# Kernel tuning notes

Measured on AMD Instinct MI355X. Metric: run time of the kernel, lower is better.

The kernel has to match this reference:

```python
import math
import jax
import jax.numpy as jnp
from jax import lax


D_MODEL = 1024
BATCH = 4
SEQ = 8192
DEPTH = 2

N_META = 16
BLOCK = 128
N_FRONT = BLOCK - N_META
ROPE_THETA = 500000.0
ROT_FRAC_DIV = 4
EPS = 1e-6
NEG_INF = -1e30
D_FF = 2816

DIFF_HEADS = 4
DIFF_HEAD_DIM = 64
DIFF_V_DIM = 2 * DIFF_HEAD_DIM
DIFF_EPS = 1e-5
MLA_HEADS = 4
MLA_NOPE = 128
MLA_ROPE = 64
MLA_V = 128
MLA_Q_RANK = 256
MLA_KV_RANK = 256
SWA_HEADS = 16
SWA_KV_HEADS = 2
SWA_GROUP = SWA_HEADS // SWA_KV_HEADS
SWA_HEAD_DIM = 64
WINDOW = 128

N_EVEN = (DEPTH + 1) // 2
N_ODD = DEPTH // 2

DIFF_QK_COLS = DIFF_HEADS * 2 * DIFF_HEAD_DIM
DIFF_V_COLS = DIFF_HEADS * DIFF_V_DIM
AB_SPLITS = (DIFF_QK_COLS,
             2 * DIFF_QK_COLS,
             2 * DIFF_QK_COLS + DIFF_V_COLS,
             2 * DIFF_QK_COLS + DIFF_V_COLS + MLA_Q_RANK,
             2 * DIFF_QK_COLS + DIFF_V_COLS + MLA_Q_RANK + MLA_KV_RANK)
AB_IN_COLS = AB_SPLITS[-1] + MLA_ROPE
AB_OUT_COLS = DIFF_V_COLS + MLA_HEADS * MLA_V
SWA_Q_COLS = SWA_HEADS * SWA_HEAD_DIM
SWA_KV_COLS = SWA_KV_HEADS * SWA_HEAD_DIM
SWA_IN_COLS = SWA_Q_COLS + 2 * SWA_KV_COLS


def rms_norm(x, g, eps=EPS):
    xf = x.astype(jnp.float32)
    y = xf * lax.rsqrt(jnp.mean(xf * xf, axis=-1, keepdims=True) + eps)
    return (y * g.astype(jnp.float32)).astype(x.dtype)


def rope_tables(pos, rot_dim):
    inv = ROPE_THETA ** (-jnp.arange(0, rot_dim, 2, dtype=jnp.float32) / rot_dim)
    ang = pos.astype(jnp.float32)[:, None] * inv[None, :]
    return jnp.cos(ang), jnp.sin(ang)


def apply_rope(x, cos, sin):
    half = x.shape[-1] // 2
    x1 = x[..., :half].astype(jnp.float32)
    x2 = x[..., half:].astype(jnp.float32)
    return jnp.concatenate([x1 * cos - x2 * sin, x2 * cos + x1 * sin], axis=-1).astype(x.dtype)


def partial_rope(x, cos, sin):
    r = x.shape[-1] // ROT_FRAC_DIV
    return jnp.concatenate([apply_rope(x[..., :r], cos, sin), x[..., r:]], axis=-1)


def swiglu(x, w_gate, w_up, w_down):
    return (jax.nn.silu(x @ w_gate) * (x @ w_up)) @ w_down


def to_blocks(a):
    b, l = a.shape[:2]
    return jnp.moveaxis(a.reshape((b, l // BLOCK, BLOCK) + a.shape[2:]), 1, 0)


def from_blocks(a):
    a = jnp.moveaxis(a, 0, 1)
    return a.reshape((a.shape[0], a.shape[1] * a.shape[2]) + a.shape[3:])


def causal_mask(q_idx, k_idx, k_valid):
    return (k_idx[None, :] <= q_idx[:, None]) & k_valid[None, :]


def diff_attention(q, k, v, lam, k_valid):
    L = q.shape[1]
    idx = jnp.arange(L)
    scale = DIFF_HEAD_DIM ** -0.5

    def block(args):
        qb, qi = args
        s = jnp.einsum('bqhcd,bkhcd->bhcqk', qb, k).astype(jnp.float32) * scale
        m = causal_mask(qi, idx, k_valid)
        p = jax.nn.softmax(jnp.where(m, s, NEG_INF), axis=-1)
        w = p[:, :, 0] - lam * p[:, :, 1]
        return jnp.einsum('bhqk,bkhe->bqhe', w.astype(v.dtype), v)

    return from_blocks(lax.map(block, (to_blocks(q), idx.reshape(-1, BLOCK))))


def mla_attention(qn, qr, kn, kr, v, k_valid):
    L = qn.shape[1]
    idx = jnp.arange(L)
    scale = (MLA_NOPE + MLA_ROPE) ** -0.5

    def block(args):
        qnb, qrb, qi = args
        s = (jnp.einsum('bqhd,bkhd->bhqk', qnb, kn)
             + jnp.einsum('bqhr,bkr->bhqk', qrb, kr)).astype(jnp.float32) * scale
        m = causal_mask(qi, idx, k_valid)
        p = jax.nn.softmax(jnp.where(m, s, NEG_INF), axis=-1)
        return jnp.einsum('bhqk,bkhe->bqhe', p.astype(v.dtype), v)

    return from_blocks(lax.map(block, (to_blocks(qn), to_blocks(qr), idx.reshape(-1, BLOCK))))


def swa_sink_attention(q, k, v, sinks, k_valid):
    L = q.shape[1]
    scale = SWA_HEAD_DIM ** -0.5
    kp = jnp.pad(k, ((0, 0), (BLOCK, 0), (0, 0), (0, 0)))
    vp = jnp.pad(v, ((0, 0), (BLOCK, 0), (0, 0), (0, 0)))
    validp = jnp.pad(k_valid, (BLOCK, 0))
    meta_k = k[:, N_FRONT:BLOCK]
    meta_v = v[:, N_FRONT:BLOCK]
    sink = sinks.reshape(SWA_KV_HEADS, SWA_GROUP)[None, :, :, None, None].astype(jnp.float32)
    band_off = jnp.arange(2 * BLOCK)
    q_off = jnp.arange(BLOCK)

    def block(args):
        qb, n = args
        start = n * BLOCK
        kb = lax.dynamic_slice_in_dim(kp, start, 2 * BLOCK, axis=1)
        vb = lax.dynamic_slice_in_dim(vp, start, 2 * BLOCK, axis=1)
        kvalid = lax.dynamic_slice_in_dim(validp, start, 2 * BLOCK, axis=0)
        q_idx = start + q_off
        k_idx = start - BLOCK + band_off
        keys = jnp.concatenate([meta_k, kb], axis=1)
        vals = jnp.concatenate([meta_v, vb], axis=1)
        s = jnp.einsum('bqhgd,bkhd->bhgqk', qb, keys).astype(jnp.float32) * scale
        dist = q_idx[:, None] - k_idx[None, :]
        is_meta = (k_idx >= N_FRONT) & (k_idx < BLOCK)
        band = kvalid[None, :] & (dist >= 0) & ((dist < WINDOW) | is_meta[None, :])
        extra = jnp.broadcast_to(n >= 2, (BLOCK, N_META))
        mask = jnp.concatenate([extra, band], axis=-1)
        s = jnp.where(mask, s, NEG_INF)
        m = jnp.maximum(jnp.max(s, axis=-1, keepdims=True), sink)
        e = jnp.exp(s - m)
        p = e / (jnp.sum(e, axis=-1, keepdims=True) + jnp.exp(sink - m))
        return jnp.einsum('bhgqk,bkhe->bqhge', p.astype(vals.dtype), vals)

    return from_blocks(lax.map(block, (to_blocks(q), jnp.arange(L // BLOCK))))


def ab_mixer(h, w_in, lq1, lk1, lq2, lk2, subln, q_norm, w_uq, kv_norm, w_ukv, w_out,
             lambda_init, cos_p, sin_p, cos_m, sin_m, k_valid):
    B, L, _ = h.shape
    proj = h @ w_in
    q_a, k_a, v_a, c_q, c_kv, k_r = jnp.split(proj, list(AB_SPLITS), axis=-1)
    q_a = partial_rope(q_a.reshape(B, L, DIFF_HEADS, 2, DIFF_HEAD_DIM), cos_p[:, None, None, :], sin_p[:, None, None, :])
    k_a = partial_rope(k_a.reshape(B, L, DIFF_HEADS, 2, DIFF_HEAD_DIM), cos_p[:, None, None, :], sin_p[:, None, None, :])
    v_a = v_a.reshape(B, L, DIFF_HEADS, DIFF_V_DIM)
    lam = (jnp.exp(jnp.sum(lq1.astype(jnp.float32) * lk1.astype(jnp.float32)))
           - jnp.exp(jnp.sum(lq2.astype(jnp.float32) * lk2.astype(jnp.float32))) + lambda_init)
    o_a = diff_attention(q_a, k_a, v_a, lam, k_valid)
    o_a = (rms_norm(o_a, subln, DIFF_EPS) * (1.0 - lambda_init)).reshape(B, L, DIFF_V_COLS)
    q_b = (rms_norm(c_q, q_norm) @ w_uq).reshape(B, L, MLA_HEADS, MLA_NOPE + MLA_ROPE)
    qn = q_b[..., :MLA_NOPE]
    qr = apply_rope(q_b[..., MLA_NOPE:], cos_m[:, None, :], sin_m[:, None, :])
    kv = (rms_norm(c_kv, kv_norm) @ w_ukv).reshape(B, L, MLA_HEADS, MLA_NOPE + MLA_V)
    kn = kv[..., :MLA_NOPE]
    v_b = kv[..., MLA_NOPE:]
    kr = apply_rope(k_r, cos_m, sin_m)
    o_b = mla_attention(qn, qr, kn, kr, v_b, k_valid).reshape(B, L, MLA_HEADS * MLA_V)
    return jnp.concatenate([o_a, o_b], axis=-1) @ w_out


def swa_mixer(h, w_qkv, b_qkv, sinks, w_out, b_out, cos_p, sin_p, k_valid):
    B, L, _ = h.shape
    proj = h @ w_qkv + b_qkv
    q, k, v = jnp.split(proj, [SWA_Q_COLS, SWA_Q_COLS + SWA_KV_COLS], axis=-1)
    q = partial_rope(q.reshape(B, L, SWA_HEADS, SWA_HEAD_DIM), cos_p[:, None, :], sin_p[:, None, :])
    k = partial_rope(k.reshape(B, L, SWA_KV_HEADS, SWA_HEAD_DIM), cos_p[:, None, :], sin_p[:, None, :])
    v = v.reshape(B, L, SWA_KV_HEADS, SWA_HEAD_DIM)
    q = q.reshape(B, L, SWA_KV_HEADS, SWA_GROUP, SWA_HEAD_DIM)
    o = swa_sink_attention(q, k, v, sinks, k_valid).reshape(B, L, SWA_Q_COLS)
    return o @ w_out + b_out


def setup_inputs(seed: int = 0) -> dict:
    key = jax.random.key(seed)
    ks = iter(jax.random.split(key, 40))

    def nrm(shape, scale):
        return jax.random.normal(next(ks), shape, jnp.float32) * scale

    def gain(shape):
        return 1.0 + nrm(shape, 0.02)

    D, F = D_MODEL, D_FF
    return {
        "x": nrm((BATCH, SEQ, D), 1.0),
        "meta_tokens": nrm((N_META, D), 1.0),
        "ffn1_norm": gain((DEPTH, D)),
        "ffn1_w_gate": nrm((DEPTH, D, F), D ** -0.5),
        "ffn1_w_up": nrm((DEPTH, D, F), D ** -0.5),
        "ffn1_w_down": nrm((DEPTH, F, D), F ** -0.5),
        "mix_norm": gain((DEPTH, D)),
        "ab_w_in": nrm((N_EVEN, D, AB_IN_COLS), D ** -0.5),
        "diff_lambda_q1": nrm((N_EVEN, DIFF_HEAD_DIM), 0.1),
        "diff_lambda_k1": nrm((N_EVEN, DIFF_HEAD_DIM), 0.1),
        "diff_lambda_q2": nrm((N_EVEN, DIFF_HEAD_DIM), 0.1),
        "diff_lambda_k2": nrm((N_EVEN, DIFF_HEAD_DIM), 0.1),
        "diff_subln": gain((N_EVEN, DIFF_V_DIM)),
        "mla_q_norm": gain((N_EVEN, MLA_Q_RANK)),
        "mla_w_uq": nrm((N_EVEN, MLA_Q_RANK, MLA_HEADS * (MLA_NOPE + MLA_ROPE)), MLA_Q_RANK ** -0.5),
        "mla_kv_norm": gain((N_EVEN, MLA_KV_RANK)),
        "mla_w_ukv": nrm((N_EVEN, MLA_KV_RANK, MLA_HEADS * (MLA_NOPE + MLA_V)), MLA_KV_RANK ** -0.5),
        "ab_w_out": nrm((N_EVEN, AB_OUT_COLS, D), AB_OUT_COLS ** -0.5),
        "swa_w_qkv": nrm((N_ODD, D, SWA_IN_COLS), D ** -0.5),
        "swa_b_qkv": nrm((N_ODD, SWA_IN_COLS), 0.02),
        "swa_sinks": nrm((N_ODD, SWA_HEADS), 0.5),
        "swa_w_out": nrm((N_ODD, SWA_Q_COLS, D), SWA_Q_COLS ** -0.5),
        "swa_b_out": nrm((N_ODD, D), 0.02),
        "ffn2_norm": gain((DEPTH, D)),
        "ffn2_w_gate": nrm((DEPTH, D, F), D ** -0.5),
        "ffn2_w_up": nrm((DEPTH, D, F), D ** -0.5),
        "ffn2_w_down": nrm((DEPTH, F, D), F ** -0.5),
        "final_norm": gain((D,)),
    }


def reference(x, meta_tokens, ffn1_norm, ffn1_w_gate, ffn1_w_up, ffn1_w_down, mix_norm,
              ab_w_in, diff_lambda_q1, diff_lambda_k1, diff_lambda_q2, diff_lambda_k2, diff_subln,
              mla_q_norm, mla_w_uq, mla_kv_norm, mla_w_ukv, ab_w_out,
              swa_w_qkv, swa_b_qkv, swa_sinks, swa_w_out, swa_b_out,
              ffn2_norm, ffn2_w_gate, ffn2_w_up, ffn2_w_down, final_norm):
    B = x.shape[0]
    meta = jnp.broadcast_to(meta_tokens[None].astype(x.dtype), (B, N_META, D_MODEL))
    h = jnp.concatenate([jnp.zeros((B, N_FRONT, D_MODEL), x.dtype), meta, x], axis=1)
    L = h.shape[1]
    idx = jnp.arange(L)
    k_valid = idx >= N_FRONT
    pos = jnp.maximum(idx - N_FRONT, 0)
    cos_p, sin_p = rope_tables(pos, DIFF_HEAD_DIM // ROT_FRAC_DIV)
    cos_m, sin_m = rope_tables(pos, MLA_ROPE)
    for l in range(DEPTH):
        h = h + 0.5 * swiglu(rms_norm(h, ffn1_norm[l]), ffn1_w_gate[l], ffn1_w_up[l], ffn1_w_down[l])
        hn = rms_norm(h, mix_norm[l])
        if l % 2 == 0:
            e = l // 2
            lambda_init = 0.8 - 0.6 * math.exp(-0.3 * l)
# ... rest of the reference not shown
```

## Files before the change

kernel.hip:

```cpp
#include <hip/hip_runtime.h>
#include <hip/hip_cooperative_groups.h>
#include <cstdio>
#include <cstdint>
#include <cmath>
namespace cg = cooperative_groups;
#ifndef MK_PER_PHASE
#define MK_PER_PHASE 0
#endif
#ifndef PROBE_MASK
#define PROBE_MASK 0u
#endif
#ifndef PROBE_N
#define PROBE_N 2
#endif
namespace pg8 {
#define PG8_LAS __attribute__((address_space(3)))
typedef unsigned short bf16_t;
typedef short bf16x8 __attribute__((ext_vector_type(8)));
typedef float f32x4 __attribute__((ext_vector_type(4)));
typedef unsigned u32x4 __attribute__((ext_vector_type(4)));
constexpr int BM = 256, BK = 64, HALF = 128, HTB = HALF * BK * 2  , STAGE_BYTES = 8 * HTB, NXCD = 8, WGM = 8;

__host__ __device__ __forceinline__ int lds_byte(int r, int c) { const int st = (r >> 4) * 2 + (c >> 5), rr = r & 15, cc = c & 31, ob = rr * 64 + cc * 2; return st * 1024 + (ob ^ (((ob >> 9) & 1) << 5)); }
__host__ __device__ __forceinline__ void stage_rc(int b, int& R, int& C) { const int st = b / 1024, sb = b % 1024, swz = sb ^ (((sb >> 9) & 1) << 5); R = (st >> 1) * 16 + swz / 64; C = (st & 1) * 32 + (swz % 64) / 2; }
__host__ __device__ __forceinline__ int perm32(int rho) { const int n = rho >> 4, i = rho & 15; return 8 * (i >> 2) + 4 * n + (i & 3); }

struct Unit { int pm, pn; };
struct Gemm { const bf16_t* A; const bf16_t* Bt; int M, N, K; };

struct StaticOrder {
    int nM, nN, nwg, G, c;
    __host__ __device__ void init(int M, int N, int G_, int c_) { nM = M / BM; nN = N / BM; nwg = nM * nN; G = G_; c = c_; }
    __host__ __device__ bool next(int i, Unit& u) const {
        const long L = (long)i * G + c; if (L >= nwg) return false;
        int wgid = (int)L; { const int q = nwg / NXCD, r = nwg % NXCD, xcd = wgid % NXCD, off = wgid / NXCD; wgid = (xcd < r ? xcd * (q + 1) : r * (q + 1) + (xcd - r) * q) + off; }
        const int nig = WGM * nN, gid = wgid / nig, fm = gid * WGM, gsz = (nM - fm) < WGM ? (nM - fm) : WGM;
        u.pm = fm + ((wgid % nig) % gsz); u.pn = (wgid % nig) / gsz; return true;
    }
    __device__ __forceinline__ void a_ready(const Unit&) const {}
    __device__ __forceinline__ void done(const Unit&) const {}
};

__device__ __forceinline__ unsigned cvt_pk_bf16(float lo, float hi) { unsigned r; asm volatile("v_cvt_pk_bf16_f32 %0, %1, %2" : "=v"(r) : "v"(lo), "v"(hi)); return r; }
template <class Epi, class Sched, bool ALIGN_EPI = false, bool SP2 = false>
__device__ __forceinline__ void gemm_phase(PG8_LAS unsigned char* lds, const Gemm g, const Sched& S, const Epi& E) {
    int tid_l = threadIdx.x; asm volatile("" : "+v"(tid_l)); const int tid = tid_l, wid = __builtin_amdgcn_readfirstlane(tid >> 6), lane = tid & 63, wr = wid >> 2, wc = wid & 3, fr = lane & 15, fq = lane >> 4;
    const int K = g.K, nt = K / BK;
    unsigned voffA[2], voffB[2];
#pragma unroll
    for (int i = 0; i < 2; ++i) { int R, C; stage_rc(tid * 16 + i * 8192, R, C); const int Rb = Epi::PERM ? ((R & ~31) + perm32(R & 31)) : R;
        voffA[i] = (unsigned)(R * K + C) * 2u; voffB[i] = (unsigned)(Rb * K + C) * 2u; }
    const size_t kstep = (size_t)(BK * 2);
    const size_t hstep = (size_t)HALF * K * 2;
    const size_t tstep = 2 * hstep;
    const unsigned ldsw = (unsigned)wid * 1024u;
    const int aoff = lds_byte(wr * 64 + fr, fq * 8), boff = lds_byte(wc * 32 + fr, fq * 8);
#define PG8_SA(b, h) (((b) * 2 + (h)) * HTB)
#define PG8_SB(b, h) ((4 + (b) * 2 + (h)) * HTB)
#define PG8_STAGE(bufoff, gbase, voff) do { _Pragma("unroll") for (int _i = 0; _i < 2; ++_i) \
        __builtin_amdgcn_global_load_lds((const unsigned*)((const char*)(gbase) + (voff)[_i]), (PG8_LAS unsigned*)(lds + (bufoff) + ldsw + _i * 8192), 16, 0, 0); } while (0)
#define PG8_LDA(dst, b, h) do { _Pragma("unroll") for (int m = 0; m < 4; ++m) _Pragma("unroll") for (int k = 0; k < 2; ++k) dst[m][k] = *(const PG8_LAS bf16x8*)(lds + PG8_SA(b, h) + aoff + m * 2048 + k * 1024); } while (0)
#define PG8_LDB(dst, b, h) do { _Pragma("unroll") for (int n = 0; n < 2; ++n) _Pragma("unroll") for (int k = 0; k < 2; ++k) dst[n][k] = *(const PG8_LAS bf16x8*)(lds + PG8_SB(b, h) + boff + n * 2048 + k * 1024); } while (0)
#define PG8_MMA(ai, bj, At, Bt) do { __builtin_amdgcn_s_setprio(1); _Pragma("unroll") for (int m = 0; m < 4; ++m) _Pragma("unroll") for (int n = 0; n < 2; ++n) _Pragma("unroll") for (int k = 0; k < 2; ++k) \
        acc[ai][bj][m][n] = __builtin_amdgcn_mfma_f32_16x16x32_bf16(Bt[n][k], At[m][k], acc[ai][bj][m][n], 0, 0, 0); __builtin_amdgcn_s_setprio(0); } while (0)
#define PG8_WAIT_V(n) asm volatile("s_waitcnt vmcnt(" #n ")" ::: "memory")
#define PG8_WAIT_L(n) asm volatile("s_waitcnt lgkmcnt(" #n ")" ::: "memory")
#define PG8_BAR __builtin_amdgcn_s_barrier()
#define PG8_SCHED __builtin_amdgcn_sched_barrier(0)
    Unit cur, nxt; int ui = 0;
    if (!S.next(0, cur)) return;
    f32x4 acc[2][2][4][2];
#pragma unroll
    for (int a = 0; a < 2; ++a)
#pragma unroll
        for (int b = 0; b < 2; ++b)
#pragma unroll
            for (int m = 0; m < 4; ++m)
#pragma unroll
                for (int n = 0; n < 2; ++n) acc[a][b][m][n] = (f32x4){0.f, 0.f, 0.f, 0.f};
    bf16x8 At[4][2], B0[2][2], B1[2][2];
// ... 96 lines not shown
constexpr float LOG2E = 1.4426950408889634f;
constexpr float NEGBIG = -1e30f;
constexpr float EPS = 1e-6f;

constexpr size_t MiB = 1u << 20;
constexpr size_t WS_CTL = 0;
constexpr size_t WS_SSQ = 1 * MiB;
constexpr size_t WS_TABP = 3 * MiB;
constexpr size_t WS_TABM = WS_TABP + 768 * 1024;
constexpr size_t WS_W = 6 * MiB;
constexpr size_t W_GU = (size_t)5632 * 1024, W_DN = (size_t)1024 * 2816;
constexpr size_t WOFF_FFN = 0;
constexpr size_t WOFF_WIN = 4 * (W_GU + W_DN);
constexpr size_t WOFF_UQ = WOFF_WIN + (size_t)NWIN * 1024;
constexpr size_t WOFF_UKV = WOFF_UQ + (size_t)NUQ * 256;
constexpr size_t WOFF_WO0 = WOFF_UKV + (size_t)NUKV * 256;
constexpr size_t WOFF_QKV = WOFF_WO0 + (size_t)1024 * 1024;
constexpr size_t WOFF_WO1 = WOFF_QKV + (size_t)NQKV * 1024;
constexpr size_t W_TOTAL = WOFF_WO1 + (size_t)1024 * 1024;
constexpr size_t WS_BQKV = WS_W + 80 * MiB;
static_assert(W_TOTAL * 2 <= 79 * MiB, "weights fit");
constexpr size_t WS_H = 87 * MiB;
constexpr size_t WS_HB = WS_H + (size_t)R * D * 4;
constexpr size_t WS_ACT = WS_HB + (size_t)R * D * 2;
constexpr size_t SZ512 = (size_t)R * 512 * 2, SZ768 = (size_t)R * 768 * 2, SZ256 = (size_t)R * 256 * 2;
constexpr size_t WS_QA = WS_ACT, WS_KA = WS_QA + SZ512, WS_VA = WS_KA + SZ512, WS_QM = WS_VA + SZ512, WS_CQ = WS_QM + SZ768, WS_CKV = WS_CQ + SZ256;
static_assert(WS_CKV + SZ256 <= WS_ACT + (size_t)R * FF * 2, "layer-0 attention inputs overlay act");
constexpr size_t WS_KM = WS_ACT + (size_t)R * FF * 2;
constexpr size_t WS_END = WS_KM + SZ768;
static_assert(WS_END <= 512 * MiB, "d_ws map fits 512 MiB");
constexpr size_t WS_QS = WS_ACT, WS_KS = WS_QS + (size_t)R * 1024 * 2, WS_VS = WS_KS + (size_t)R * 128 * 2, WS_OS = WS_VS + (size_t)R * 128 * 2;
static_assert(WS_OS + (size_t)R * 1024 * 2 <= WS_KM, "layer-1 attention buffers overlay act");
constexpr size_t OUT_OAB = 0, OUT_VM = (size_t)R * 1024 * 2;
static_assert(OUT_VM + SZ512 <= (size_t)NB * SEQ * D * 4, "d_out scratch");

constexpr int LDS_BYTES = 147456, LDS_MISC = 131072;

struct Args {
    const float* in[28]; float* out; unsigned char* ws; int ph_lo, ph_hi;
};

#define GAS __attribute__((address_space(1)))
typedef const GAS float* gcf;
DI gcf INP(int i) { asm volatile("" : "+s"(i)); return ((const gcf*)__builtin_amdgcn_kernarg_segment_ptr())[i]; }
DI unsigned pk_bf16(float lo, float hi) { f32x2_t v = {lo, hi}; bf16x2_t b = __builtin_convertvector(v, bf16x2_t); return __builtin_bit_cast(unsigned, b); }
DI float bf_lo(unsigned u) { return __uint_as_float(u << 16); }
DI float bf_hi(unsigned u) { return __uint_as_float(u & 0xffff0000u); }
DI int row_pos(int row) { const int i = row % LROW; return i > NFRONT ? i - NFRONT : 0; }
DI int permP(int d) { return d < 16 ? ((d & 1) ? (d >> 1) + 8 : (d >> 1)) : d; }
DI int permM(int d) { return (d & 1) ? (d >> 1) + 32 : (d >> 1); }
DI float wave_sum(float v) {
#pragma unroll
    for (int o = 1; o < 64; o <<= 1) v += __shfl_xor(v, o);
    return v;
}
DI void rope8(f32x4& v0, f32x4& v1, const float2* tab) {
    const float2 t0 = tab[0], t1 = tab[1], t2 = tab[2], t3 = tab[3];
    f32x4 a = v0, b = v1;
    v0[0] = a[0] * t0.x - a[1] * t0.y; v0[1] = a[1] * t0.x + a[0] * t0.y;
    v0[2] = a[2] * t1.x - a[3] * t1.y; v0[3] = a[3] * t1.x + a[2] * t1.y;
    v1[0] = b[0] * t2.x - b[1] * t2.y; v1[1] = b[1] * t2.x + b[0] * t2.y;
    v1[2] = b[2] * t3.x - b[3] * t3.y; v1[3] = b[3] * t3.x + b[2] * t3.y;
}
DI u32x4 pack8(const f32x4& a, const f32x4& b) { u32x4 w; w.x = pk_bf16(a[0], a[1]); w.y = pk_bf16(a[2], a[3]); w.z = pk_bf16(b[0], b[1]); w.w = pk_bf16(b[2], b[3]); return w; }

#define EPI_ROW(ai, m) (u.pm * 256 + (ai) * 128 + wr * 64 + (m) * 16 + fr)
typedef const f32x4 (&AccRef)[2][2][4][2];
// ... 16 lines not shown
                    const f32x4 g = acc[ai][0][m][n] * rstd, up = acc[ai][1][m][n] * rstd;
#pragma unroll
                    for (int e = 0; e < 4; ++e) o[n][e] = g[e] * __builtin_amdgcn_rcpf(1.0f + __builtin_amdgcn_exp2f(-g[e] * LOG2E)) * up[e];
                }
                *(u32x4*)(O + (size_t)row * FF + f0) = pack8(o[0], o[1]);
            }
    }
};

struct EpiResid {
    static constexpr bool PERM = true, AFTER_DRAIN = false;
    unsigned char* ws; int ssq_idx; int has_bias; float alpha;
    DI void operator()(AccRef acc, const pg8::Unit& u, int wr, int wc, int fr, int fq) const {
        float* h = (float*)(ws + WS_H); bf16_t* hb = (bf16_t*)(ws + WS_HB); float* ssq_out = (float*)(ws + WS_SSQ) + (size_t)ssq_idx * R; gcf bias = has_bias ? INP(22) : nullptr;
#pragma unroll
        for (int ai = 0; ai < 2; ++ai)
#pragma unroll
            for (int m = 0; m < 4; ++m) {
                const int row = EPI_ROW(ai, m); if (m == 0) asm volatile("" ::: "memory");
                float ss = 0.f;
#pragma unroll
                for (int bj = 0; bj < 2; ++bj) {
                    const int c = u.pn * 256 + bj * 128 + wc * 32 + fq * 8;
                    float* hp = h + (size_t)row * D + c;
                    f32x4 h0 = __builtin_nontemporal_load((const f32x4*)hp), h1 = __builtin_nontemporal_load((const f32x4*)(hp + 4));
                    h0 += acc[ai][bj][m][0] * alpha; h1 += acc[ai][bj][m][1] * alpha;
                    if (bias) { h0 += *(const GAS f32x4*)(bias + c); h1 += *(const GAS f32x4*)(bias + c + 4); }
                    __builtin_nontemporal_store(h0, (f32x4*)hp); __builtin_nontemporal_store(h1, (f32x4*)(hp + 4));
                    *(u32x4*)(hb + (size_t)row * D + c) = pack8(h0, h1);
                    ss += (h0[0] * h0[0] + h0[1] * h0[1]) + (h0[2] * h0[2] + h0[3] * h0[3]) + (h1[0] * h1[0] + h1[1] * h1[1]) + (h1[2] * h1[2] + h1[3] * h1[3]);
                }
                ss += __shfl_xor(ss, 16); ss += __shfl_xor(ss, 32);
                if (fq == 0) atomicAdd(ssq_out + row, ss);
            }
    }
};

struct EpiWin {
    static constexpr bool PERM = true, AFTER_DRAIN = false;
    unsigned char* ws; float qscale;
    DI void operator()(AccRef acc, const pg8::Unit& u, int wr, int wc, int fr, int fq) const {
        const float* ssq = (const float*)(ws + WS_SSQ) + (size_t)1 * R; float* ssq_cq = (float*)(ws + WS_SSQ) + (size_t)7 * R; float* ssq_ckv = (float*)(ws + WS_SSQ) + (size_t)8 * R;
        bf16_t *QA = (bf16_t*)(ws + WS_QA), *KA = (bf16_t*)(ws + WS_KA), *VA = (bf16_t*)(ws + WS_VA), *CQ = (bf16_t*)(ws + WS_CQ), *CKV = (bf16_t*)(ws + WS_CKV), *KM = (bf16_t*)(ws + WS_KM);
        const float2* tabP = (const float2*)(ws + WS_TABP); const float2* tabM = (const float2*)(ws + WS_TABM);
        const int pn = u.pn;
#pragma unroll
        for (int ai = 0; ai < 2; ++ai)
#pragma unroll
            for (int m = 0; m < 4; ++m) {
                const int row = EPI_ROW(ai, m); asm volatile("" ::: "memory");
                const int pos = row_pos(row);
                const float rstd = rsqrtf(ssq[row] * (1.0f / D) + EPS);
                float ss = 0.f;
#pragma unroll
                for (int bj = 0; bj < 2; ++bj) {
                    const int cl = bj * 128 + wc * 32 + fq * 8;
                    f32x4 v0 = acc[ai][bj][m][0] * rstd, v1 = acc[ai][bj][m][1] * rstd;
                    if (pn < 4) {
                        if ((cl & 63) < 16) rope8(v0, v1, tabP + pos * 8 + ((cl & 63) >> 1));
                        if (pn < 2) { v0 *= qscale; v1 *= qscale; }
                        bf16_t* dst = (pn < 2 ? QA : KA) + (size_t)row * 512 + (pn & 1) * 256 + cl;
                        *(u32x4*)dst = pack8(v0, v1);
                    } else if (pn < 6) {
                        *(u32x4*)(VA + (size_t)row * 512 + (pn - 4) * 256 + cl) = pack8(v0, v1);
                    } else if (pn < 8) {
                        *(u32x4*)((pn == 6 ? CQ : CKV) + (size_t)row * 256 + cl) = pack8(v0, v1);
// ... 142 lines not shown
        u32x4 w0, w1;
        w0.x = pk_bf16(s0[8 * s + 0], s0[8 * s + 1]); w0.y = pk_bf16(s0[8 * s + 2], s0[8 * s + 3]); w0.z = pk_bf16(s0[8 * s + 4], s0[8 * s + 5]); w0.w = pk_bf16(s0[8 * s + 6], s0[8 * s + 7]);
        w1.x = pk_bf16(s1[8 * s + 0], s1[8 * s + 1]); w1.y = pk_bf16(s1[8 * s + 2], s1[8 * s + 3]); w1.z = pk_bf16(s1[8 * s + 4], s1[8 * s + 5]); w1.w = pk_bf16(s1[8 * s + 6], s1[8 * s + 7]);
        pb[s] = __builtin_bit_cast(bf16x8, w0); pb[2 + s] = __builtin_bit_cast(bf16x8, w1);
    }
    __builtin_amdgcn_s_setprio(1);
#pragma unroll
    for (int g = 0; g < 4; ++g) {
        bf16x8 vnext[DV / 32];
        if (PFV) {
            if (g < 3) {
#pragma unroll
                for (int dt = 0; dt < DV / 32; ++dt) { const s16x4 lo = tr_read(vb + (16 * (g + 1)) * VP + dt * 64), hi = tr_read(vb + (16 * (g + 1) + 8) * VP + dt * 64); vnext[dt] = __builtin_shufflevector(lo, hi, 0, 1, 2, 3, 4, 5, 6, 7); }
            }
            asm volatile("" ::: "memory");
        } else {
            asm volatile("" ::: "memory");
#pragma unroll
            for (int dt = 0; dt < DV / 32; ++dt) { const s16x4 lo = tr_read(vb + (16 * g) * VP + dt * 64), hi = tr_read(vb + (16 * g + 8) * VP + dt * 64); vcur[dt] = __builtin_shufflevector(lo, hi, 0, 1, 2, 3, 4, 5, 6, 7); }
        }
#pragma unroll
        for (int dt = 0; dt < DV / 32; ++dt) o[dt] = MFMA32(vcur[dt], pb[g], o[dt]);
        if (PFV && g < 3) {
#pragma unroll
            for (int dt = 0; dt < DV / 32; ++dt) vcur[dt] = vnext[dt];
        }
    }
    __builtin_amdgcn_s_setprio(0);
}

template <int NCH, int N>
DI void tile_load(u32x4 (&reg)[N], const bf16_t* src  , int pitch, int tid) {
#pragma unroll
    for (int i = 0; i < N; ++i) { const int c = tid + 512 * i, key = c / NCH, part = c % NCH; const unsigned off = (unsigned)(key * pitch + part * 8) * 2u;
        reg[i] = *(const u32x4*)((const unsigned char*)src + off); }
}
template <int NCH, int N, int PB>
DI void tile_store(const u32x4 (&reg)[N], LAS unsigned char* buf, int tid) {
#pragma unroll
    for (int i = 0; i < N; ++i) { const int c = tid + 512 * i, key = c / NCH, part = c % NCH; *(LAS u32x4*)(buf + key * PB + part * 16) = reg[i]; }
}

template <int DQK, int DV>
DI void causal_attn(LAS unsigned char* lds, const bf16_t* Qp, int qpitch, const bf16_t* Kp, int kpitch, const bf16_t* Vp, int vpitch, int q0, f32x16 (&o)[DV / 32], int tid) {
    constexpr int KP = DQK * 2 + 16, VP = DV * 2 + 64, KBUF = 64 * KP, VBUF = 64 * VP;
    constexpr int KCH = DQK / 8, VCH = DV / 8, KN = 64 * KCH / 512, VN = 64 * VCH / 512;
    LAS unsigned char* Kb = lds; LAS unsigned char* Vb = lds + 2 * KBUF;
    const int lane = tid & 63, w = tid >> 6, r = lane & 31, h = lane >> 5, qw = q0 + 32 * w;
    const int qtrue = qw + r, qrow = qtrue < 0 ? 0 : (qtrue > LROW - 1 ? LROW - 1 : qtrue);
    bf16x8 qf[DQK / 16];
#pragma unroll
    for (int ks = 0; ks < DQK / 16; ++ks) qf[ks] = *(const bf16x8*)(Qp + (size_t)qrow * qpitch + ks * 16 + h * 8);
    float m = NEGBIG, l = 0.f;
#pragma unroll
    for (int dt = 0; dt < DV / 32; ++dt)
#pragma unroll
        for (int i = 0; i < 16; ++i) o[dt][i] = 0.f;
    const int qlast = (q0 + 255 > LROW - 1) ? LROW - 1 : q0 + 255, ktend = qlast >> 6;
    const bool wactive = (qw + 31 >= NFRONT);
    u32x4 kreg[KN], vreg[VN];
    tile_load<KCH, KN>(kreg, Kp + (size_t)64 * kpitch, kpitch, tid); tile_load<VCH, VN>(vreg, Vp + (size_t)64 * vpitch, vpitch, tid);
    tile_store<KCH, KN, KP>(kreg, Kb, tid); tile_store<VCH, VN, VP>(vreg, Vb, tid);
    __syncthreads();
    int cur = 0;
    for (int kt = 1; kt <= ktend; ++kt) {
        if (kt < ktend) { tile_load<KCH, KN>(kreg, Kp + (size_t)(64 * (kt + 1)) * kpitch, kpitch, tid); tile_load<VCH, VN>(vreg, Vp + (size_t)(64 * (kt + 1)) * vpitch, vpitch, tid); }
        if (wactive && 64 * kt <= qw + 31) {
            const LAS unsigned char* Ks = Kb + cur * KBUF; const LAS unsigned char* Vs = Vb + cur * VBUF;
// ... 265 lines not shown
            const int pos = e / 40, i = e % 40;
            const double ex = (i < 8) ? (double)(2 * i) / 16.0 : (double)(2 * (i - 8)) / 64.0;
            const double inv = exp2(-ex * 18.931568569324174);
            double rev = (double)pos * inv * 0.15915494309189535;
            rev -= floor(rev);
            const float f = (float)rev;
            const float2 cs = make_float2(__builtin_amdgcn_cosf(f), __builtin_amdgcn_sinf(f));
            if (i < 8) tabP[pos * 8 + i] = cs; else tabM[pos * 32 + (i - 8)] = cs;
        }
    }
    { float* bp = (float*)(a.ws + WS_BQKV); gcf bq = INP(19); for (int i = gt; i < NQKV; i += nthr) bp[i] = bq[srccol(4, i)]; }
    {
        float* H = (float*)(a.ws + WS_H); bf16_t* HB = (bf16_t*)(a.ws + WS_HB);
        for (int row = gw; row < R; row += NGW) {
            const int b = row / LROW, i = row % LROW;
            gcf src = (i < NFRONT) ? nullptr : (i < 128 ? INP(1) + (size_t)(i - NFRONT) * D : INP(0) + ((size_t)b * SEQ + (i - 128)) * D);
            float s = 0.f;
#pragma unroll
            for (int j = 0; j < 4; ++j) {
                f32x4 v = {0.f, 0.f, 0.f, 0.f};
                if (src) v = *(const GAS f32x4*)(src + 256 * j + 4 * lane);
                *(f32x4*)(H + (size_t)row * D + 256 * j + 4 * lane) = v;
                u32x2 w; w.x = pk_bf16(v[0], v[1]); w.y = pk_bf16(v[2], v[3]);
                *(u32x2*)(HB + (size_t)row * D + 256 * j + 4 * lane) = w;
                s += (v[0] * v[0] + v[1] * v[1]) + (v[2] * v[2] + v[3] * v[3]);
            }
            s = wave_sum(s);
            if (lane == 0) ssq[row] = s;
        }
    }
    convert_weights(a.ws, lds, tid, 0, W_ITEMS_L0, gw, NGW);
}

constexpr int NPH_ = 17;
__global__ void __launch_bounds__(512, 2) fwd(Args a) {
    extern __shared__ __attribute__((aligned(16))) unsigned char lds_raw[];
    LAS unsigned char* lds = (LAS unsigned char*)lds_raw;
    volatile LAS unsigned* misc = (volatile LAS unsigned*)(lds + LDS_MISC);
    cg::grid_group grid = cg::this_grid();
    volatile LAS unsigned* xst = (volatile LAS unsigned*)(lds + 147392);
    if (threadIdx.x == 0) { xst[0] = 0u; xst[1] = 0u; }
    __syncthreads();
    int tid = threadIdx.x, bid = blockIdx.x;
    unsigned char* ws = a.ws;
#define ssq ((float*)(ws + WS_SSQ))
#define H ((float*)(ws + WS_H))
#define HB ((bf16_t*)(ws + WS_HB))
#define ACT ((bf16_t*)(ws + WS_ACT))
#define WB ((bf16_t*)(ws + WS_W))
#define tabP ((const float2*)(ws + WS_TABP))
#define tabM ((const float2*)(ws + WS_TABM))
#define QA ((bf16_t*)(ws + WS_QA))
#define KA ((bf16_t*)(ws + WS_KA))
#define VA ((bf16_t*)(ws + WS_VA))
#define QM ((bf16_t*)(ws + WS_QM))
#define CQ ((bf16_t*)(ws + WS_CQ))
#define CKV ((bf16_t*)(ws + WS_CKV))
#define KM ((bf16_t*)(ws + WS_KM))
#define OAB ((bf16_t*)((unsigned char*)a.out + OUT_OAB))
#define VM ((bf16_t*)((unsigned char*)a.out + OUT_VM))
#define QS ((bf16_t*)(ws + WS_QS))
#define KS ((bf16_t*)(ws + WS_KS))
#define VS ((bf16_t*)(ws + WS_VS))
#define OS ((bf16_t*)(ws + WS_OS))
    const int lo = a.ph_lo, hi = a.ph_hi;
#define IN(k) (lo <= (k) && (k) < hi)
#define REPS(k)
#define SEAM(k) do { if (IN(k) && IN((k) + 1)) { if ((k) == 0 || !(lo == 0 && hi == NPH_)) grid.sync(); else { XcdBarrier xb_; xb_.bar = (unsigned*)(a.ws + WS_CTL) + 4096; xb_.x = xb_xcc_id(); xb_.st = xst; xcd_barrier(xb_); } } } while (0)
#define RUN_GEMM(EpiT, E, Aptr, Bptr, N_, K_) do { int k_rt = (K_); asm volatile("" : "+s"(k_rt)); pg8::Gemm g{(Aptr), (Bptr), R, (N_), k_rt}; pg8::StaticOrder S; S.init(R, (N_), (int)gridDim.x, bid); \
        pg8::gemm_phase<EpiT, pg8::StaticOrder, true, true>(lds, g, S, (E)); } while (0)

#define LAUNDER_TID() do { tid = threadIdx.x; asm volatile("" : "+v"(tid)); { size_t z_ = 0; asm volatile("" : "+s"(z_)); ws = a.ws + z_; } bid = blockIdx.x; asm volatile("" : "+s"(bid)); } while (0)
    if (IN(0)) { LAUNDER_TID(); REPS(0) { prologue(a, lds, tid); __syncthreads(); } }
    SEAM(0);
    if (lo == 0 && hi == NPH_) (void)xcd_barrier_post((unsigned*)(a.ws + WS_CTL) + 4096, xst);
    int ph = 1;
    for (int l = 0; l < 2; ++l) {
        const bf16_t* Wgu1 = WB + WOFF_FFN + (size_t)(2 * l) * (W_GU + W_DN);
        if (IN(ph)) { LAUNDER_TID(); EpiSwiglu E{ws, 3 * l}; REPS(ph) RUN_GEMM(EpiSwiglu, E, HB, Wgu1, 5632, D); }
        SEAM(ph); ++ph;
        if (IN(ph)) { LAUNDER_TID(); EpiResid E{ws, 3 * l + 1, 0, 0.5f}; RUN_GEMM(EpiResid, E, ACT, Wgu1 + W_GU, D, FF);
            if (l == 0) {
                const int b0 = gridDim.x > 16 ? 8 : 0, nbk = (int)gridDim.x - b0;
                if (bid >= b0) convert_weights(ws, lds, tid, W_ITEMS_L0, W_ITEMS, (bid - b0) * 8 + (tid >> 6), nbk * 8);
            } }
        SEAM(ph); ++ph;
        if (l == 0) {
            if (IN(ph)) { LAUNDER_TID(); EpiWin E{ws, 0.125f * LOG2E}; RUN_GEMM(EpiWin, E, HB, WB + WOFF_WIN, NWIN, D); }
            SEAM(ph); ++ph;
            if (IN(ph)) { LAUNDER_TID();
                REPS(ph) { EpiUq E{ws, 0.07216878364870322f * LOG2E}; RUN_GEMM(EpiUq, E, CQ, WB + WOFF_UQ, NUQ, 256); }
                REPS(ph) { EpiUkv E{ws, (unsigned char*)a.out}; RUN_GEMM(EpiUkv, E, CKV, WB + WOFF_UKV, NUKV, 256); }
            }
            SEAM(ph); ++ph;
            if (IN(ph)) { LAUNDER_TID();
                LAUNDER_TID();
                if (tid < 64) {
                    const float s1 = wave_sum(INP(8)[tid] * INP(9)[tid]), s2 = wave_sum(INP(10)[tid] * INP(11)[tid]);
                    if (tid == 0) misc[1] = __float_as_uint(__expf(s1) - __expf(s2) + 0.2f);
                }
                __syncthreads();
                AttnL0 A{QA, KA, VA, QM, KM, VM, OAB, INP(12), __uint_as_float(misc[1])};
                unsigned* qctr = (unsigned*)(ws + WS_CTL);
                REPS(ph) {
                for (;;) {
                    if (tid == 0) misc[0] = atomicAdd(qctr, 1u);
                    __syncthreads();
                    const unsigned idx = misc[0];
                    __syncthreads();
                    if (idx >= 33u * 16u) break;
                    const int t = 32 - (int)(idx >> 4), rem = idx & 15;
                    attn_unit_diff(lds, A, rem & 3, rem >> 2, t, tid);
                }
                asm volatile("" ::: "memory");
                for (;;) {
                    if (tid == 0) misc[0] = atomicAdd(qctr + 64, 1u);
                    __syncthreads();
                    const unsigned idx = misc[0];
                    __syncthreads();
                    if (idx >= 33u * 16u) break;
                    const int t = 32 - (int)(idx >> 4), rem = idx & 15;
                    attn_unit_mla(lds, A, rem & 3, rem >> 2, t, tid);
                }
                }
            }
            SEAM(ph); ++ph;
            if (IN(ph)) { LAUNDER_TID(); EpiResid E{ws, 2, 0, 1.0f}; RUN_GEMM(EpiResid, E, OAB, WB + WOFF_WO0, D, D); }
            SEAM(ph); ++ph;
        } else {
            if (IN(ph)) { LAUNDER_TID(); EpiQkvS E{ws, 0.125f * LOG2E}; RUN_GEMM(EpiQkvS, E, HB, WB + WOFF_QKV, NQKV, D); }
            SEAM(ph); ++ph;
            if (IN(ph)) { LAUNDER_TID();
                LAUNDER_TID();
                AttnL1 A{QS, KS, VS, OS, INP(20)};
                REPS(ph) for (int u = bid; u < NB * 2 * 65; u += gridDim.x) { const int b = u / 130, rem = u % 130; attn_unit_swa(lds, A, b, rem / 65, rem % 65, tid); }
            }
            SEAM(ph); ++ph;
            if (IN(ph)) { LAUNDER_TID(); EpiResid E{ws, 5, 1, 1.0f}; RUN_GEMM(EpiResid, E, OS, WB + WOFF_WO1, D, D); }
            SEAM(ph); ++ph;
        }
        const bf16_t* Wgu2 = WB + WOFF_FFN + (size_t)(2 * l + 1) * (W_GU + W_DN);
        if (IN(ph)) { LAUNDER_TID(); EpiSwiglu E{ws, 3 * l + 2}; REPS(ph) RUN_GEMM(EpiSwiglu, E, HB, Wgu2, 5632, D); }
        SEAM(ph); ++ph;
        if (IN(ph)) { LAUNDER_TID(); EpiResid E{ws, 3 * l + 3, 0, 0.5f}; RUN_GEMM(EpiResid, E, ACT, Wgu2 + W_GU, D, FF); }
        SEAM(ph); ++ph;
    }
    if (IN(ph)) { LAUNDER_TID();
        LAUNDER_TID();
        const int lane = tid & 63, gw = bid * 8 + (tid >> 6), NGW = gridDim.x * 8;
        gcf gf = INP(27);
        REPS(ph) for (int s = gw; s < NB * SEQ; s += NGW) {
            const int row = (s / SEQ) * LROW + 128 + (s % SEQ);
            const float rstd = rsqrtf(ssq[(size_t)6 * R + row] * (1.0f / D) + EPS);
#pragma unroll
            for (int j = 0; j < 4; ++j) {
                const f32x4 v = *(const f32x4*)(H + (size_t)row * D + 256 * j + 4 * lane), gg = *(const GAS f32x4*)(gf + 256 * j + 4 * lane);
                *(f32x4*)(a.out + (size_t)s * D + 256 * j + 4 * lane) = v * rstd * gg;
            }
        }
    }
}
constexpr int NPH = 17;

extern "C" void kernel_launch(void* const* d_in, const int* in_sizes, int n_in, void* d_out, int out_size, void* d_ws, size_t ws_size, hipStream_t stream) {
    static int grid = 0;
    if (grid == 0) {
        if (n_in != 28 || out_size != NB * SEQ * D || ws_size < WS_END) { fprintf(stderr, "kernel_launch: unexpected problem (n_in %d out %d ws %zu)\n", n_in, out_size, ws_size); grid = -1; return; }
        int dev = 0, cus = 0, per = 0;
        (void)hipGetDevice(&dev); (void)hipDeviceGetAttribute(&cus, hipDeviceAttributeMultiprocessorCount, dev);
        (void)hipFuncSetAttribute((const void*)fwd, hipFuncAttributeMaxDynamicSharedMemorySize, LDS_BYTES);
        (void)hipOccupancyMaxActiveBlocksPerMultiprocessor(&per, (const void*)fwd, 512, LDS_BYTES);
        (void)hipGetLastError();
        grid = cus > 0 ? cus : 256;
    }
    if (grid < 0) return;
    Args a{};
    for (int i = 0; i < 28; ++i) a.in[i] = (const float*)d_in[i];
    a.out = (float*)d_out; a.ws = (unsigned char*)d_ws;
#if MK_PER_PHASE
    for (int p = 0; p < NPH; ++p) {
        const int reps = ((PROBE_MASK >> p) & 1u) ? PROBE_N : 1;
        for (int r = 0; r < reps; ++r) {
            if (p == 5 && r > 0) (void)hipMemsetAsync(d_ws, 0, 1024, stream);
            a.ph_lo = p; a.ph_hi = p + 1; hipLaunchKernelGGL(fwd, dim3(grid), dim3(512), LDS_BYTES, stream, a);
        }
    }
#else
    a.ph_lo = 0; a.ph_hi = NPH;
    void* args[] = {&a};
    hipError_t e = hipLaunchCooperativeKernel((const void*)fwd, dim3(grid), dim3(512), args, LDS_BYTES, stream);
    if (e != hipSuccess) fprintf(stderr, "cooperative launch failed: %s (grid %d)\n", hipGetErrorString(e), grid);
#endif
}
```

Baseline: 4.549 ms.

## Split-K the tail-wave tiles of residual GEMMs with a separate fixup phase

Residual-output GEMMs (N=1024) have a tile count that is not a multiple of the grid, which leaves a partial last wave. The full waves now run as before, and the leftover tiles are split along K into 256-wide slices spread across all blocks. Each slice writes fp32 partials to scratch in the output buffer, and a new fixup phase sums them and applies the residual, bf16 copy and sum-of-squares epilogue. This is meant to remove tail-wave idle time. In exchange it adds six extra grid-wide barriers and extra scratch traffic.

New measurement: 4.398 ms. 3.3% less time.

```diff
diff --git a/kernel.hip b/kernel.hip
--- a/kernel.hip
+++ b/kernel.hip
@@ -26,7 +26,7 @@
 __host__ __device__ __forceinline__ int perm32(int rho) { const int n = rho >> 4, i = rho & 15; return 8 * (i >> 2) + 4 * n + (i & 3); }
 
 struct Unit { int pm, pn; };
-struct Gemm { const bf16_t* A; const bf16_t* Bt; int M, N, K; };
+struct Gemm { const bf16_t* A; const bf16_t* Bt; int M, N, K, nt; };
 
 struct StaticOrder {
     int nM, nN, nwg, G, c;
@@ -40,12 +40,31 @@
     __device__ __forceinline__ void a_ready(const Unit&) const {}
     __device__ __forceinline__ void done(const Unit&) const {}
 };
+struct CapOrder {
+    StaticOrder b; int cap;
+    __host__ __device__ void init(int M, int N, int G_, int c_, int cap_) { b.init(M, N, G_, c_); cap = cap_; }
+    __host__ __device__ __forceinline__ static void unit_of(const StaticOrder& o, int L, Unit& u) {
+        int wgid = L; { const int q = o.nwg / NXCD, r = o.nwg % NXCD, xcd = wgid % NXCD, off = wgid / NXCD; wgid = (xcd < r ? xcd * (q + 1) : r * (q + 1) + (xcd - r) * q) + off; }
+        const int nig = WGM * o.nN, gid = wgid / nig, fm = gid * WGM, gsz = (o.nM - fm) < WGM ? (o.nM - fm) : WGM;
+        u.pm = fm + ((wgid % nig) % gsz); u.pn = (wgid % nig) / gsz;
+    }
+    __host__ __device__ __forceinline__ bool next(int i, Unit& u) const { const long L = (long)i * b.G + b.c; if (L >= cap) return false; unit_of(b, (int)L, u); return true; }
+    __device__ __forceinline__ void a_ready(const Unit&) const {}
+    __device__ __forceinline__ void done(const Unit&) const {}
+};
+struct OneUnit {
+    Unit u;
+    __host__ __device__ __forceinline__ bool next(int i, Unit& o) const { if (i != 0) return false; o = u; return true; }
+    __device__ __forceinline__ void a_ready(const Unit&) const {}
+    __device__ __forceinline__ void done(const Unit&) const {}
+};
+
 
 __device__ __forceinline__ unsigned cvt_pk_bf16(float lo, float hi) { unsigned r; asm volatile("v_cvt_pk_bf16_f32 %0, %1, %2" : "=v"(r) : "v"(lo), "v"(hi)); return r; }
 template <class Epi, class Sched, bool ALIGN_EPI = false, bool SP2 = false>
 __device__ __forceinline__ void gemm_phase(PG8_LAS unsigned char* lds, const Gemm g, const Sched& S, const Epi& E) {
     int tid_l = threadIdx.x; asm volatile("" : "+v"(tid_l)); const int tid = tid_l, wid = __builtin_amdgcn_readfirstlane(tid >> 6), lane = tid & 63, wr = wid >> 2, wc = wid & 3, fr = lane & 15, fq = lane >> 4;
-    const int K = g.K, nt = K / BK;
+    const int K = g.K, nt = g.nt > 0 ? g.nt : K / BK;
     unsigned voffA[2], voffB[2];
 #pragma unroll
     for (int i = 0; i < 2; ++i) { int R, C; stage_rc(tid * 16 + i * 8192, R, C); const int Rb = Epi::PERM ? ((R & ~31) + perm32(R & 31)) : R;
@@ -208,7 +227,8 @@
 constexpr size_t WS_QS = WS_ACT, WS_KS = WS_QS + (size_t)R * 1024 * 2, WS_VS = WS_KS + (size_t)R * 128 * 2, WS_OS = WS_VS + (size_t)R * 128 * 2;
 static_assert(WS_OS + (size_t)R * 1024 * 2 <= WS_KM, "layer-1 attention buffers overlay act");
 constexpr size_t OUT_OAB = 0, OUT_VM = (size_t)R * 1024 * 2;
-static_assert(OUT_VM + SZ512 <= (size_t)NB * SEQ * D * 4, "d_out scratch");
+constexpr size_t OUT_SPLIT = 98 * MiB;
+static_assert(OUT_VM + SZ512 <= OUT_SPLIT && OUT_SPLIT + (size_t)8 * 11 * 65536 * 4 <= (size_t)NB * SEQ * D * 4, "d_out scratch");
 
 constexpr int LDS_BYTES = 147456, LDS_MISC = 131072;
 
@@ -291,6 +311,25 @@
                 }
                 ss += __shfl_xor(ss, 16); ss += __shfl_xor(ss, 32);
                 if (fq == 0) atomicAdd(ssq_out + row, ss);
+            }
+    }
+};
+
+struct EpiPartial {
+    static constexpr bool PERM = true, AFTER_DRAIN = false;
+    unsigned char* outb; int e, sl;
+    DI void operator()(AccRef acc, const pg8::Unit& u, int wr, int wc, int fr, int fq) const {
+        float* sp = (float*)(outb + OUT_SPLIT) + ((size_t)e * 11 + sl) * 65536;
+#pragma unroll
+        for (int ai = 0; ai < 2; ++ai)
+#pragma unroll
+            for (int m = 0; m < 4; ++m) {
+                const int rl = ai * 128 + wr * 64 + m * 16 + fr;
+#pragma unroll
+                for (int bj = 0; bj < 2; ++bj) {
+                    float* p = sp + rl * 256 + bj * 128 + wc * 32 + fq * 8;
+                    *(f32x4*)p = acc[ai][bj][m][0]; *(f32x4*)(p + 4) = acc[ai][bj][m][1];
+                }
             }
     }
 };
@@ -499,8 +538,7 @@
 template <int NCH, int N>
 DI void tile_load(u32x4 (&reg)[N], const bf16_t* src  , int pitch, int tid) {
 #pragma unroll
-    for (int i = 0; i < N; ++i) { const int c = tid + 512 * i, key = c / NCH, part = c % NCH; const unsigned off = (unsigned)(key * pitch + part * 8) * 2u;
-        reg[i] = *(const u32x4*)((const unsigned char*)src + off); }
+    for (int i = 0; i < N; ++i) { const int c = tid + 512 * i, key = c / NCH, part = c % NCH; reg[i] = *(const u32x4*)(src + (size_t)key * pitch + part * 8); }
 }
 template <int NCH, int N, int PB>
 DI void tile_store(const u32x4 (&reg)[N], LAS unsigned char* buf, int tid) {
@@ -832,7 +870,7 @@
     convert_weights(a.ws, lds, tid, 0, W_ITEMS_L0, gw, NGW);
 }
 
-constexpr int NPH_ = 17;
+constexpr int NPH_ = 23;
 __global__ void __launch_bounds__(512, 2) fwd(Args a) {
     extern __shared__ __attribute__((aligned(16))) unsigned char lds_raw[];
     LAS unsigned char* lds = (LAS unsigned char*)lds_raw;
@@ -871,6 +909,22 @@
         pg8::gemm_phase<EpiT, pg8::StaticOrder, true, true>(lds, g, S, (E)); } while (0)
 
 #define LAUNDER_TID() do { tid = threadIdx.x; asm volatile("" : "+v"(tid)); { size_t z_ = 0; asm volatile("" : "+s"(z_)); ws = a.ws + z_; } bid = blockIdx.x; asm volatile("" : "+s"(bid)); } while (0)
+#define RUN_RESID(E_, Aptr, Bptr, K_) do { int k_rt = (K_); asm volatile("" : "+s"(k_rt)); \
+        pg8::StaticOrder S0; S0.init(R, D, (int)gridDim.x, bid); const int G_ = (int)gridDim.x, cap_ = (S0.nwg / G_) * G_, nleft_ = S0.nwg - cap_; \
+        { pg8::Gemm g{(Aptr), (Bptr), R, D, k_rt, 0}; pg8::CapOrder S; S.init(R, D, G_, bid, cap_); pg8::gemm_phase<EpiResid, pg8::CapOrder, true, true>(lds, g, S, (E_)); } \
+        { const int NS_ = k_rt >> 8; \
+          for (int j_ = bid; j_ < nleft_ * NS_; j_ += G_) { const int e_ = j_ / NS_, sl_ = j_ % NS_; pg8::OneUnit S1; pg8::CapOrder::unit_of(S0, cap_ + e_, S1.u); \
+              int nt_rt = 4; asm volatile("" : "+s"(nt_rt)); pg8::Gemm g{(Aptr) + sl_ * 256, (Bptr) + sl_ * 256, R, D, k_rt, nt_rt}; EpiPartial EA{(unsigned char*)a.out, e_, sl_}; pg8::gemm_phase<EpiPartial, pg8::OneUnit, true, true>(lds, g, S1, EA); } } } while (0)
+#define RUN_FIXUP(ssq_idx_, has_bias_, alpha_, NS_) do { pg8::StaticOrder S0; S0.init(R, D, (int)gridDim.x, bid); const int G_ = (int)gridDim.x, cap_ = (S0.nwg / G_) * G_, nleft_ = S0.nwg - cap_; \
+        const int lane_ = tid & 63; float* ssqo_ = ssq + (size_t)(ssq_idx_) * R; \
+        for (int idx_ = bid * 8 + (tid >> 6); idx_ < nleft_ * 256; idx_ += G_ * 8) { const int e_ = idx_ >> 8, rl_ = idx_ & 255; pg8::Unit u_; pg8::CapOrder::unit_of(S0, cap_ + e_, u_); \
+            const int row_ = u_.pm * 256 + rl_, c_ = u_.pn * 256 + lane_ * 4; const float* sp_ = (const float*)((unsigned char*)a.out + OUT_SPLIT) + (size_t)e_ * 11 * 65536 + rl_ * 256 + lane_ * 4; \
+            f32x4 acc_ = *(const f32x4*)sp_; \
+            _Pragma("unroll") for (int s_ = 1; s_ < (NS_); ++s_) acc_ += *(const f32x4*)(sp_ + (size_t)s_ * 65536); \
+            f32x4 h4_ = *(const f32x4*)(H + (size_t)row_ * D + c_) + acc_ * (alpha_); \
+            if (has_bias_) h4_ += *(const GAS f32x4*)(INP(22) + c_); \
+            *(f32x4*)(H + (size_t)row_ * D + c_) = h4_; u32x2 w_; w_.x = pk_bf16(h4_[0], h4_[1]); w_.y = pk_bf16(h4_[2], h4_[3]); *(u32x2*)(HB + (size_t)row_ * D + c_) = w_; \
+            const float ss_ = wave_sum((h4_[0] * h4_[0] + h4_[1] * h4_[1]) + (h4_[2] * h4_[2] + h4_[3] * h4_[3])); if (lane_ == 0) atomicAdd(ssqo_ + row_, ss_); } } while (0)
     if (IN(0)) { LAUNDER_TID(); REPS(0) { prologue(a, lds, tid); __syncthreads(); } }
     SEAM(0);
     if (lo == 0 && hi == NPH_) (void)xcd_barrier_post((unsigned*)(a.ws + WS_CTL) + 4096, xst);
@@ -879,11 +933,10 @@
         const bf16_t* Wgu1 = WB + WOFF_FFN + (size_t)(2 * l) * (W_GU + W_DN);
         if (IN(ph)) { LAUNDER_TID(); EpiSwiglu E{ws, 3 * l}; REPS(ph) RUN_GEMM(EpiSwiglu, E, HB, Wgu1, 5632, D); }
         SEAM(ph); ++ph;
-        if (IN(ph)) { LAUNDER_TID(); EpiResid E{ws, 3 * l + 1, 0, 0.5f}; RUN_GEMM(EpiResid, E, ACT, Wgu1 + W_GU, D, FF);
-            if (l == 0) {
-                const int b0 = gridDim.x > 16 ? 8 : 0, nbk = (int)gridDim.x - b0;
-                if (bid >= b0) convert_weights(ws, lds, tid, W_ITEMS_L0, W_ITEMS, (bid - b0) * 8 + (tid >> 6), nbk * 8);
-            } }
+        if (IN(ph)) { LAUNDER_TID(); EpiResid E{ws, 3 * l + 1, 0, 0.5f}; RUN_RESID(E, ACT, Wgu1 + W_GU, FF);
+            if (l == 0) convert_weights(ws, lds, tid, W_ITEMS_L0, W_ITEMS, bid * 8 + (tid >> 6), (int)gridDim.x * 8); }
+        SEAM(ph); ++ph;
+        if (IN(ph)) { LAUNDER_TID(); RUN_FIXUP(3 * l + 1, 0, 0.5f, 11); }
         SEAM(ph); ++ph;
         if (l == 0) {
             if (IN(ph)) { LAUNDER_TID(); EpiWin E{ws, 0.125f * LOG2E}; RUN_GEMM(EpiWin, E, HB, WB + WOFF_WIN, NWIN, D); }
@@ -925,7 +978,9 @@
                 }
             }
             SEAM(ph); ++ph;
-            if (IN(ph)) { LAUNDER_TID(); EpiResid E{ws, 2, 0, 1.0f}; RUN_GEMM(EpiResid, E, OAB, WB + WOFF_WO0, D, D); }
+            if (IN(ph)) { LAUNDER_TID(); EpiResid E{ws, 2, 0, 1.0f}; RUN_RESID(E, OAB, WB + WOFF_WO0, D); }
+            SEAM(ph); ++ph;
+            if (IN(ph)) { LAUNDER_TID(); RUN_FIXUP(2, 0, 1.0f, 4); }
             SEAM(ph); ++ph;
         } else {
             if (IN(ph)) { LAUNDER_TID(); EpiQkvS E{ws, 0.125f * LOG2E}; RUN_GEMM(EpiQkvS, E, HB, WB + WOFF_QKV, NQKV, D); }
@@ -936,13 +991,17 @@
                 REPS(ph) for (int u = bid; u < NB * 2 * 65; u += gridDim.x) { const int b = u / 130, rem = u % 130; attn_unit_swa(lds, A, b, rem / 65, rem % 65, tid); }
             }
             SEAM(ph); ++ph;
-            if (IN(ph)) { LAUNDER_TID(); EpiResid E{ws, 5, 1, 1.0f}; RUN_GEMM(EpiResid, E, OS, WB + WOFF_WO1, D, D); }
+            if (IN(ph)) { LAUNDER_TID(); EpiResid E{ws, 5, 1, 1.0f}; RUN_RESID(E, OS, WB + WOFF_WO1, D); }
+            SEAM(ph); ++ph;
+            if (IN(ph)) { LAUNDER_TID(); RUN_FIXUP(5, 1, 1.0f, 4); }
             SEAM(ph); ++ph;
         }
         const bf16_t* Wgu2 = WB + WOFF_FFN + (size_t)(2 * l + 1) * (W_GU + W_DN);
         if (IN(ph)) { LAUNDER_TID(); EpiSwiglu E{ws, 3 * l + 2}; REPS(ph) RUN_GEMM(EpiSwiglu, E, HB, Wgu2, 5632, D); }
         SEAM(ph); ++ph;
-        if (IN(ph)) { LAUNDER_TID(); EpiResid E{ws, 3 * l + 3, 0, 0.5f}; RUN_GEMM(EpiResid, E, ACT, Wgu2 + W_GU, D, FF); }
+        if (IN(ph)) { LAUNDER_TID(); EpiResid E{ws, 3 * l + 3, 0, 0.5f}; RUN_RESID(E, ACT, Wgu2 + W_GU, FF); }
+        SEAM(ph); ++ph;
+        if (IN(ph)) { LAUNDER_TID(); RUN_FIXUP(3 * l + 3, 0, 0.5f, 11); }
         SEAM(ph); ++ph;
     }
     if (IN(ph)) { LAUNDER_TID();
@@ -960,7 +1019,7 @@
         }
     }
 }
-constexpr int NPH = 17;
+constexpr int NPH = 23;
 
 extern "C" void kernel_launch(void* const* d_in, const int* in_sizes, int n_in, void* d_out, int out_size, void* d_ws, size_t ws_size, hipStream_t stream) {
     static int grid = 0;
@@ -981,7 +1040,7 @@
     for (int p = 0; p < NPH; ++p) {
         const int reps = ((PROBE_MASK >> p) & 1u) ? PROBE_N : 1;
         for (int r = 0; r < reps; ++r) {
-            if (p == 5 && r > 0) (void)hipMemsetAsync(d_ws, 0, 1024, stream);
+            if (p == 6 && r > 0) (void)hipMemsetAsync(d_ws, 0, 1024, stream);
             a.ph_lo = p; a.ph_hi = p + 1; hipLaunchKernelGGL(fwd, dim3(grid), dim3(512), LDS_BYTES, stream, a);
         }
     }
```
